# Performance work log

Measured on AMD Instinct MI355X. Metric: run time of the kernel, lower is better.

## Reference

```python
"""Interleaved hybrid decoder trunk: 2 layers, short gated conv mixer / chunked causal spatial-gating mixer, each followed by a causal ConvFFN.

Inputs:
  x          (BATCH, SEQ, D_MODEL) float32 residual stream
  parameters stacked per mixer type (A: short-conv layers, B: spatial-gating layers) and per layer for the FFN.
Output:
  (BATCH, SEQ, D_MODEL) float32, after the final RMSNorm.
"""
import jax, jax.numpy as jnp
from jax import lax

D_MODEL = 2048
BATCH = 2
SEQ = 8192
DEPTH = 2

N_MIXERS = 2
CONV_WIDTH = 3
CHUNK = 128
SG_GROUPS = 8
SG_WIDTH = D_MODEL
D_FF = 5632
RMS_EPS = 1e-5
N_A = (DEPTH + 1) // 2
N_B = DEPTH // 2


def rmsnorm(x, g):
    xf = x.astype(jnp.float32)
    inv = lax.rsqrt(jnp.mean(xf * xf, axis=-1, keepdims=True) + RMS_EPS)
    return (xf * inv).astype(x.dtype) * g


def causal_dwconv3(x, w):
    """Depthwise causal conv over positions. x: (B,S,C), w: (3,C); y[t] = w0 x[t-2] + w1 x[t-1] + w2 x[t]."""
    s = x.shape[1]
    xp = jnp.pad(x, ((0, 0), (CONV_WIDTH - 1, 0), (0, 0)))
    return xp[:, :s] * w[0] + xp[:, 1:s + 1] * w[1] + xp[:, 2:s + 2] * w[2]


def short_conv_mixer(h, w_in, w_conv, w_out):
    """y = W_out( B * conv3( C * xs ) ), [B, C, xs] = W_in h."""
    bcx = jnp.einsum('bsd,de->bse', h, w_in)
    gb, gc, xs = jnp.split(bcx, 3, axis=-1)
    y = gb * causal_dwconv3(gc * xs, w_conv)
    return jnp.einsum('bsd,de->bse', y, w_out)


def spatial_gating_mixer(h, w_in, v_norm, w_s, b_s, w_out):
    """gMLP spatial gating inside 128-position chunks, causal (lower-triangular W_s per head group)."""
    bsz, s, _ = h.shape
    z = jax.nn.gelu(jnp.einsum('bsd,de->bse', h, w_in))
    u, v = jnp.split(z, 2, axis=-1)
    v = rmsnorm(v, v_norm)
    n_chunks = s // CHUNK
    vr = v.reshape(bsz, n_chunks, CHUNK, SG_GROUPS, SG_WIDTH // SG_GROUPS)
    mask = jnp.tril(jnp.ones((CHUNK, CHUNK), dtype=w_s.dtype))
    ws = w_s * mask
    mixed = jnp.einsum('hts,bnshc->bnthc', ws, vr) + b_s.T[None, None, :, :, None]
    gate = mixed.reshape(bsz, s, SG_WIDTH)
    return jnp.einsum('bsd,de->bse', u * gate, w_out)


def conv_ffn(h, w_up, conv_w, conv_b, w_down):
    """Gated MLP with a causal depthwise conv between up-projection and activation."""
    up = jnp.einsum('bsd,df->bsf', h, w_up)
    up = causal_dwconv3(up, conv_w) + conv_b
    g, a = jnp.split(up, 2, axis=-1)
    return jnp.einsum('bsf,fd->bsd', jax.nn.silu(g) * a, w_down)


def setup_inputs(seed: int = 0) -> dict:
    key = jax.random.key(seed)
    ks = jax.random.split(key, 20)
    f32 = jnp.float32
    D = D_MODEL
    def nrm(k, shape, scale):
        return jax.random.normal(k, shape, f32) * scale
    def gain(k, shape):
        return 1.0 + 0.02 * jax.random.normal(k, shape, f32)
    return {
        "x": nrm(ks[0], (BATCH, SEQ, D), 1.0),
        "a_norm": gain(ks[1], (N_A, D)),
        "a_in": nrm(ks[2], (N_A, D, 3 * D), D ** -0.5),
        "a_conv": nrm(ks[3], (N_A, CONV_WIDTH, D), CONV_WIDTH ** -0.5),
        "a_out": nrm(ks[4], (N_A, D, D), D ** -0.5),
        "b_norm": gain(ks[5], (N_B, D)),
        "b_in": nrm(ks[6], (N_B, D, 2 * SG_WIDTH), D ** -0.5),
        "b_vnorm": gain(ks[7], (N_B, SG_WIDTH)),
        "b_ws": nrm(ks[8], (N_B, SG_GROUPS, CHUNK, CHUNK), CHUNK ** -0.5),
        "b_bs": gain(ks[9], (N_B, SG_GROUPS, CHUNK)),
        "b_out": nrm(ks[10], (N_B, SG_WIDTH, D), SG_WIDTH ** -0.5),
        "f_norm": gain(ks[11], (DEPTH, D)),
        "f_up": nrm(ks[12], (DEPTH, D, 2 * D_FF), D ** -0.5),
        "f_conv_w": nrm(ks[13], (DEPTH, CONV_WIDTH, 2 * D_FF), CONV_WIDTH ** -0.5),
        "f_conv_b": nrm(ks[14], (DEPTH, 2 * D_FF), 0.01),
        "f_down": nrm(ks[15], (DEPTH, D_FF, D), D_FF ** -0.5),
        "final_norm": gain(ks[16], (D,)),
    }


def reference(x, a_norm, a_in, a_conv, a_out, b_norm, b_in, b_vnorm, b_ws, b_bs, b_out,
              f_norm, f_up, f_conv_w, f_conv_b, f_down, final_norm):
    for i in range(DEPTH):
        j = i // N_MIXERS
        if i % N_MIXERS == 0:
            h = rmsnorm(x, a_norm[j])
            x = x + short_conv_mixer(h, a_in[j], a_conv[j], a_out[j])
        else:
            h = rmsnorm(x, b_norm[j])
            x = x + spatial_gating_mixer(h, b_in[j], b_vnorm[j], b_ws[j], b_bs[j], b_out[j])
        h = rmsnorm(x, f_norm[i])
        x = x + conv_ffn(h, f_up[i], f_conv_w[i], f_conv_b[i], f_down[i])
    return rmsnorm(x, final_norm)
```

## Files before the change

### kernel.hip

```cpp
#include <hip/hip_runtime.h>
#include <hip/hip_cooperative_groups.h>
#include <cstdio>
namespace cg = cooperative_groups;

#define LAS __attribute__((address_space(3)))
typedef unsigned short bf16_t;
typedef short bf16x8 __attribute__((ext_vector_type(8)));
typedef float f32x4 __attribute__((ext_vector_type(4)));
typedef unsigned u32x4 __attribute__((ext_vector_type(4)));
typedef unsigned u32x2 __attribute__((ext_vector_type(2)));

constexpr int DM = 2048, SEQ = 8192, MROWS = 16384, DFF = 5632, NUP = 11264, NAIN = 6144, NBIN = 4096;
constexpr float RMS_EPS = 1e-5f;
constexpr size_t MiB = 1u << 20;
constexpr size_t OFF_SS = 0;
constexpr size_t OFF_W_AIN = 1 * MiB;
constexpr size_t OFF_W_AOUT = OFF_W_AIN + 24 * MiB;
constexpr size_t OFF_W_UP0 = OFF_W_AOUT + 8 * MiB;
constexpr size_t OFF_W_DN0 = OFF_W_UP0 + 44 * MiB;
constexpr size_t OFF_W_BIN = OFF_W_DN0 + 22 * MiB;
constexpr size_t OFF_W_BOUT = OFF_W_BIN + 16 * MiB;
constexpr size_t OFF_W_UP1 = OFF_W_BOUT + 8 * MiB;
constexpr size_t OFF_W_DN1 = OFF_W_UP1 + 44 * MiB;
constexpr size_t OFF_XB = OFF_W_DN1 + 22 * MiB;
constexpr size_t OFF_BIG = OFF_XB + 64 * MiB;
constexpr size_t OFF_HALO = OFF_BIG + 352 * MiB;
constexpr size_t WS_NEED = OFF_HALO + 22 * MiB;

constexpr int LDS_BYTES = 132096;

__device__ __forceinline__ unsigned cvt_pk_bf16(float lo, float hi) { unsigned r; asm volatile("v_cvt_pk_bf16_f32 %0, %1, %2" : "=v"(r) : "v"(lo), "v"(hi)); return r; }
__device__ __forceinline__ float bf_lo(unsigned w) { return __uint_as_float(w << 16); }
__device__ __forceinline__ float bf_hi(unsigned w) { return __uint_as_float(w & 0xffff0000u); }
__device__ __forceinline__ float wave_sum(float v) {
#pragma unroll
    for (int o = 1; o < 64; o <<= 1) v += __shfl_xor(v, o);
    return v;
}
__device__ __forceinline__ float fast_rcp(float x) { return __builtin_amdgcn_rcpf(x); }
__device__ __forceinline__ float gelu_tanh(float x) {
    const float u = 0.7978845608028654f * (x + 0.044715f * x * x * x);
    return x * fast_rcp(1.0f + __builtin_amdgcn_exp2f(-2.8853900817779268f * u));
}
__device__ __forceinline__ float silu(float x) { return x * fast_rcp(1.0f + __builtin_amdgcn_exp2f(-1.4426950408889634f * x)); }
__device__ __forceinline__ float inv_rms(float ss) { return 1.0f / sqrtf(ss * (1.0f / DM) + RMS_EPS); }

constexpr int BM = 256, BK = 64, HALF = 128, HTB = HALF * BK * 2, NXCD = 8, WGM = 8;
__device__ __forceinline__ int lds_byte(int r, int c) { const int st = (r >> 4) * 2 + (c >> 5), rr = r & 15, cc = c & 31, ob = rr * 64 + cc * 2; return st * 1024 + (ob ^ (((ob >> 9) & 1) << 5)); }
__device__ __forceinline__ void stage_rc(int b, int& R, int& C) { const int st = b / 1024, sb = b % 1024, swz = sb ^ (((sb >> 9) & 1) << 5); R = (st >> 1) * 16 + swz / 64; C = (st & 1) * 32 + (swz % 64) / 2; }
__device__ __forceinline__ int perm32(int rho) { const int n = rho >> 4, i = rho & 15; return 8 * (i >> 2) + 4 * n + (i & 3); }

struct Unit { int pm, pn; };
struct StaticOrder {
    int nM, nN, nwg, G, c;
    __device__ void init(int M, int N, int G_, int c_) { nM = M / BM; nN = N / BM; nwg = nM * nN; G = G_; c = c_; }
    __device__ bool next(int i, Unit& u) const {
        const long L = (long)i * G + c; if (L >= nwg) return false;
        int wgid = (int)L; { const int q = nwg / NXCD, r = nwg % NXCD, xcd = wgid % NXCD, off = wgid / NXCD; wgid = (xcd < r ? xcd * (q + 1) : r * (q + 1) + (xcd - r) * q) + off; }
        const int nig = WGM * nN, gid = wgid / nig, fm = gid * WGM, gsz = (nM - fm) < WGM ? (nM - fm) : WGM;
        u.pm = fm + ((wgid % nig) % gsz); u.pn = (wgid % nig) / gsz; return true;
    }
};

template <int MODE> struct Epi {
    bf16_t* O; int ldo; const float* ss_in; float* ss_out; const float* base; float* outf; bf16_t* xb; bf16_t* halo;
    __device__ __forceinline__ void operator()(const f32x4 (&acc)[2][2][4][2], const Unit& u, int wr, int wc, int fr, int fq) const {
        const int row0 = u.pm * BM + wr * 64 + fr, col0 = u.pn * BM + wc * 32 + 8 * fq;
#pragma unroll
        for (int ai = 0; ai < 2; ++ai)
#pragma unroll
            for (int m = 0; m < 4; ++m) {
                const int row = row0 + ai * HALF + m * 16;
                if (MODE != 3) {
                    const float inv = inv_rms(ss_in[row]);
                    float sq = 0.f;
#pragma unroll
                    for (int bj = 0; bj < 2; ++bj) {
                        f32x4 v0 = acc[ai][bj][m][0] * inv, v1 = acc[ai][bj][m][1] * inv;
                        if (MODE == 2) {
#pragma unroll
                            for (int j = 0; j < 4; ++j) { v0[j] = gelu_tanh(v0[j]); v1[j] = gelu_tanh(v1[j]); sq += v0[j] * v0[j] + v1[j] * v1[j]; }
                        }
                        u32x4 w; w.x = cvt_pk_bf16(v0[0], v0[1]); w.y = cvt_pk_bf16(v0[2], v0[3]); w.z = cvt_pk_bf16(v1[0], v1[1]); w.w = cvt_pk_bf16(v1[2], v1[3]);
                        *(u32x4*)(O + (size_t)row * ldo + col0 + bj * HALF) = w;
                        if (MODE == 1) { if ((m & 1) && fr >= 14) *(u32x4*)(halo + (size_t)((row >> 5) * 2 + (fr - 14)) * NUP + col0 + bj * HALF) = w; }
                    }
                    if (MODE == 2) {
                        if (u.pn >= 8) { sq += __shfl_xor(sq, 16); sq += __shfl_xor(sq, 32); if (fq == 0) atomicAdd(ss_out + row, sq); }
                    }
                } else {
                    float sq = 0.f;
#pragma unroll
                    for (int bj = 0; bj < 2; ++bj) {
                        const size_t off = (size_t)row * DM + col0 + bj * HALF;
                        const f32x4 b0 = *(const f32x4*)(base + off), b1 = *(const f32x4*)(base + off + 4);
                        const f32x4 v0 = acc[ai][bj][m][0] + b0, v1 = acc[ai][bj][m][1] + b1;
                        *(f32x4*)(outf + off) = v0; *(f32x4*)(outf + off + 4) = v1;
                        u32x4 w; w.x = cvt_pk_bf16(v0[0], v0[1]); w.y = cvt_pk_bf16(v0[2], v0[3]); w.z = cvt_pk_bf16(v1[0], v1[1]); w.w = cvt_pk_bf16(v1[2], v1[3]);
                        *(u32x4*)(xb + off) = w;
#pragma unroll
                        for (int j = 0; j < 4; ++j) sq += v0[j] * v0[j] + v1[j] * v1[j];
                    }
                    sq += __shfl_xor(sq, 16); sq += __shfl_xor(sq, 32);
                    if (fq == 0) atomicAdd(ss_out + row, sq);
                }
            }
    }
};

template <class EpiT>
__device__ __forceinline__ void gemm_phase(LAS unsigned char* lds, const bf16_t* A, int lda, const bf16_t* Bt, int Mg, int N, int K, const EpiT& E) {
    const int tid = threadIdx.x, wid = __builtin_amdgcn_readfirstlane(tid >> 6), lane = tid & 63, wr = wid >> 2, wc = wid & 3, fr = lane & 15, fq = lane >> 4;
    const int nt = K / BK;
    StaticOrder S; S.init(Mg, N, (int)gridDim.x, (int)blockIdx.x);
    unsigned voffA[2], voffB[2];
#pragma unroll
    for (int i = 0; i < 2; ++i) { int R, C; stage_rc(tid * 16 + i * 8192, R, C); const int Rb = (R & ~31) + perm32(R & 31);
        voffA[i] = (unsigned)(R * lda + C) * 2u; voffB[i] = (unsigned)(Rb * K + C) * 2u; }
    const size_t kstep = (size_t)(BK * 2);
    const size_t hstepA = (size_t)HALF * lda * 2, hstepB = (size_t)HALF * K * 2;
    const size_t tstepA = 2 * hstepA, tstepB = 2 * hstepB;
    const unsigned ldsw = (unsigned)wid * 1024u;
    const int aoff = lds_byte(wr * 64 + fr, fq * 8), boff = lds_byte(wc * 32 + fr, fq * 8);
#define PG8_SA(b, h) (((b) * 2 + (h)) * HTB)
#define PG8_SB(b, h) ((4 + (b) * 2 + (h)) * HTB)
#define PG8_STAGE(bufoff, gbase, voff) do { _Pragma("unroll") for (int _i = 0; _i < 2; ++_i) \
        __builtin_amdgcn_global_load_lds((const unsigned*)((const char*)(gbase) + (voff)[_i]), (LAS unsigned*)(lds + (bufoff) + ldsw + _i * 8192), 16, 0, 0); } while (0)
#define PG8_LDA(dst, b, h) do { _Pragma("unroll") for (int m = 0; m < 4; ++m) _Pragma("unroll") for (int k = 0; k < 2; ++k) dst[m][k] = *(const LAS bf16x8*)(lds + PG8_SA(b, h) + aoff + m * 2048 + k * 1024); } while (0)
#define PG8_LDB(dst, b, h) do { _Pragma("unroll") for (int n = 0; n < 2; ++n) _Pragma("unroll") for (int k = 0; k < 2; ++k) dst[n][k] = *(const LAS bf16x8*)(lds + PG8_SB(b, h) + boff + n * 2048 + k * 1024); } while (0)
#define PG8_MMA(ai, bj, At, Bt_) do { __builtin_amdgcn_s_setprio(1); _Pragma("unroll") for (int m = 0; m < 4; ++m) _Pragma("unroll") for (int n = 0; n < 2; ++n) _Pragma("unroll") for (int k = 0; k < 2; ++k) \
        acc[ai][bj][m][n] = __builtin_amdgcn_mfma_f32_16x16x32_bf16(Bt_[n][k], At[m][k], acc[ai][bj][m][n], 0, 0, 0); __builtin_amdgcn_s_setprio(0); } while (0)
#define PG8_WAIT_V(n) asm volatile("s_waitcnt vmcnt(" #n ")" ::: "memory")
#define PG8_WAIT_L(n) asm volatile("s_waitcnt lgkmcnt(" #n ")" ::: "memory")
#define PG8_BAR __builtin_amdgcn_s_barrier()
#define PG8_SCHED __builtin_amdgcn_sched_barrier(0)
    Unit cur, nxt; int ui = 0;
    if (!S.next(0, cur)) return;
    f32x4 acc[2][2][4][2];
#pragma unroll
    for (int a = 0; a < 2; ++a)
#pragma unroll
        for (int b = 0; b < 2; ++b)
#pragma unroll
            for (int m = 0; m < 4; ++m)
#pragma unroll
                for (int n = 0; n < 2; ++n) acc[a][b][m][n] = (f32x4){0.f, 0.f, 0.f, 0.f};
    bf16x8 At[4][2], B0[2][2], B1[2][2];
    const char* cA = (const char*)A + (size_t)cur.pm * tstepA; const char* cB = (const char*)Bt + (size_t)cur.pn * tstepB;
    PG8_STAGE(PG8_SB(0, 0), cB, voffB); PG8_STAGE(PG8_SA(0, 0), cA, voffA); PG8_STAGE(PG8_SB(0, 1), cB + hstepB, voffB); PG8_STAGE(PG8_SA(0, 1), cA + hstepA, voffA);
    if (wr == 1) PG8_BAR;
    PG8_WAIT_V(4); PG8_BAR;
    PG8_STAGE(PG8_SB(1, 0), cB + kstep, voffB); PG8_STAGE(PG8_SA(1, 0), cA + kstep, voffA); PG8_STAGE(PG8_SB(1, 1), cB + hstepB + kstep, voffB);
    PG8_WAIT_V(6); PG8_BAR;
    for (;;) {
        const bool has_next = S.next(ui + 1, nxt);
        const char* nA = has_next ? (const char*)A + (size_t)nxt.pm * tstepA : cA; const char* nB = has_next ? (const char*)Bt + (size_t)nxt.pn * tstepB : cB;
        for (int t = 0; t < nt; t += 2) {
            const bool last = (t == nt - 2);
            const char* a1 = cA + (size_t)(t + 1) * kstep;
            const char* a2 = last ? nA : cA + (size_t)(t + 2) * kstep; const char* b2 = last ? nB : cB + (size_t)(t + 2) * kstep;
            const char* a3 = a2 + kstep; const char* b3 = b2 + kstep;
            PG8_LDB(B0, 0, 0); PG8_SCHED; PG8_LDA(At, 0, 0); PG8_STAGE(PG8_SA(1, 1), a1 + hstepA, voffA);
            PG8_WAIT_L(8); PG8_BAR; PG8_WAIT_L(0); PG8_MMA(0, 0, At, B0); PG8_BAR; PG8_SCHED;
            PG8_LDB(B1, 0, 1); PG8_STAGE(PG8_SB(0, 0), b2, voffB);
            PG8_BAR; PG8_WAIT_L(0); PG8_MMA(0, 1, At, B1); PG8_BAR;
            PG8_LDA(At, 0, 1); PG8_STAGE(PG8_SA(0, 0), a2, voffA);
            PG8_BAR; PG8_WAIT_L(0); PG8_MMA(1, 0, At, B0); PG8_BAR; PG8_SCHED;
            PG8_STAGE(PG8_SB(0, 1), b2 + hstepB, voffB);
            PG8_WAIT_V(6); PG8_BAR; PG8_MMA(1, 1, At, B1); PG8_BAR;
            PG8_LDB(B0, 1, 0); PG8_SCHED; PG8_LDA(At, 1, 0); PG8_STAGE(PG8_SA(0, 1), a2 + hstepA, voffA);
            PG8_WAIT_L(8); PG8_BAR; PG8_WAIT_L(0); PG8_MMA(0, 0, At, B0); PG8_BAR; PG8_SCHED;
            PG8_LDB(B1, 1, 1); PG8_STAGE(PG8_SB(1, 0), b3, voffB);
            PG8_BAR; PG8_WAIT_L(0); PG8_MMA(0, 1, At, B1); PG8_BAR;
            PG8_LDA(At, 1, 1); PG8_STAGE(PG8_SA(1, 0), a3, voffA);
            PG8_BAR; PG8_WAIT_L(0); PG8_MMA(1, 0, At, B0); PG8_BAR; PG8_SCHED;
            PG8_STAGE(PG8_SB(1, 1), b3 + hstepB, voffB);
            PG8_WAIT_V(6); PG8_BAR; PG8_MMA(1, 1, At, B1); PG8_BAR;
        }
        E(acc, cur, wr, wc, fr, fq);
        if (!has_next) break;
#pragma unroll
        for (int a = 0; a < 2; ++a)
#pragma unroll
            for (int b = 0; b < 2; ++b)
#pragma unroll
                for (int m = 0; m < 4; ++m)
#pragma unroll
                    for (int n = 0; n < 2; ++n) acc[a][b][m][n] = (f32x4){0.f, 0.f, 0.f, 0.f};
        cur = nxt; cA = nA; cB = nB; ++ui;
    }
    PG8_WAIT_V(0);
    if (wr == 0) PG8_BAR;
    PG8_BAR;
#undef PG8_SA
#undef PG8_SB
#undef PG8_STAGE
#undef PG8_LDA
#undef PG8_LDB
#undef PG8_MMA
#undef PG8_WAIT_V
#undef PG8_WAIT_L
#undef PG8_BAR
#undef PG8_SCHED
}

__device__ __forceinline__ void p0_transpose_item(const float* W, int K, int N, bf16_t* WT, const float* gain, LAS float* scr, int item, int lane) {
    const int nblk = N / 32, kb = item / nblk, nb = item % nblk, k0 = 64 * kb, n0 = 32 * nb;
#pragma unroll 8
    for (int i = 0; i < 32; ++i) { const int kk = 2 * i + (lane >> 5); const float gk = gain ? gain[k0 + kk] : 1.0f; scr[kk * 33 + (lane & 31)] = W[(size_t)(k0 + kk) * N + n0 + (lane & 31)] * gk; }
    asm volatile("s_waitcnt lgkmcnt(0)" ::: "memory");
    const int c = lane & 7;
#pragma unroll
    for (int j = 0; j < 4; ++j) { const int n = (lane >> 3) + 8 * j; const LAS float* s = scr + (8 * c) * 33 + n;
        u32x4 o; o.x = cvt_pk_bf16(s[0 * 33], s[1 * 33]); o.y = cvt_pk_bf16(s[2 * 33], s[3 * 33]); o.z = cvt_pk_bf16(s[4 * 33], s[5 * 33]); o.w = cvt_pk_bf16(s[6 * 33], s[7 * 33]);
        *(u32x4*)(WT + (size_t)(n0 + n) * K + k0 + 8 * c) = o; }
    asm volatile("s_waitcnt lgkmcnt(0)" ::: "memory");
}

struct Params { const float* in[17]; float* out; unsigned char* ws; };

__device__ __forceinline__ void phase0(const Params& p, LAS unsigned char* lds, int gw, int NGW, int wave, int lane) {
    unsigned char* ws = p.ws;
    LAS float* scr = (LAS float*)(lds + wave * 16384);
    constexpr int I_AIN = (DM / 64) * (NAIN / 32), I_SQ = (DM / 64) * (DM / 32), I_UP = (DM / 64) * (NUP / 32), I_DN = (DFF / 64) * (DM / 32), I_BIN = (DM / 64) * (NBIN / 32);
    constexpr int NITEMS = I_AIN + 2 * I_SQ + 2 * I_UP + 2 * I_DN + I_BIN;
    for (int it = gw; it < NITEMS; it += NGW) {
        int r = it;
        if (r < I_AIN) { p0_transpose_item(p.in[2], DM, NAIN, (bf16_t*)(ws + OFF_W_AIN), p.in[1], scr, r, lane); continue; } r -= I_AIN;
        if (r < I_SQ) { p0_transpose_item(p.in[4], DM, DM, (bf16_t*)(ws + OFF_W_AOUT), nullptr, scr, r, lane); continue; } r -= I_SQ;
        if (r < I_UP) { p0_transpose_item(p.in[12], DM, NUP, (bf16_t*)(ws + OFF_W_UP0), p.in[11], scr, r, lane); continue; } r -= I_UP;
        if (r < I_DN) { p0_transpose_item(p.in[15], DFF, DM, (bf16_t*)(ws + OFF_W_DN0), nullptr, scr, r, lane); continue; } r -= I_DN;
        if (r < I_BIN) { p0_transpose_item(p.in[6], DM, NBIN, (bf16_t*)(ws + OFF_W_BIN), p.in[5], scr, r, lane); continue; } r -= I_BIN;
        if (r < I_SQ) { p0_transpose_item(p.in[10], DM, DM, (bf16_t*)(ws + OFF_W_BOUT), nullptr, scr, r, lane); continue; } r -= I_SQ;
        if (r < I_UP) { p0_transpose_item(p.in[12] + (size_t)DM * NUP, DM, NUP, (bf16_t*)(ws + OFF_W_UP1), p.in[11] + DM, scr, r, lane); continue; } r -= I_UP;
        p0_transpose_item(p.in[15] + (size_t)DFF * DM, DFF, DM, (bf16_t*)(ws + OFF_W_DN1), nullptr, scr, r, lane);
    }
    float* ss = (float*)(ws + OFF_SS);
    bf16_t* xb = (bf16_t*)(ws + OFF_XB);
    for (int m = gw; m < MROWS; m += NGW) {
        const f32x4* xr = (const f32x4*)(p.in[0] + (size_t)m * DM) + lane;
        f32x4 v[8]; float s = 0.f;
#pragma unroll
        for (int j = 0; j < 8; ++j) { v[j] = xr[64 * j]; s += (v[j][0] * v[j][0] + v[j][1] * v[j][1]) + (v[j][2] * v[j][2] + v[j][3] * v[j][3]); }
        s = wave_sum(s);
        u32x2* o = (u32x2*)(xb + (size_t)m * DM) + lane;
#pragma unroll
        for (int j = 0; j < 8; ++j) { u32x2 w; w.x = cvt_pk_bf16(v[j][0], v[j][1]); w.y = cvt_pk_bf16(v[j][2], v[j][3]); o[64 * j] = w; }
        if (lane == 0) ss[m] = s;
    }
    for (int i = gw * 64 + lane; i < 5 * MROWS; i += NGW * 64) ss[MROWS + i] = 0.f;
}

__device__ __forceinline__ void phase_mixA(bf16_t* bcx, const float* cw, int gw, int NGW, int lane) {
    for (int it = gw; it < (MROWS / 32) * 4; it += NGW) {
        const int seg = it >> 2, cb = it & 3, t0 = seg * 32, j = cb * 512 + lane * 8;
        float w0[8], w1[8], w2[8], pm2[8], pm1[8];
#pragma unroll
        for (int q = 0; q < 2; ++q) { const f32x4 a = *(const f32x4*)(cw + j + 4 * q), b = *(const f32x4*)(cw + DM + j + 4 * q), c = *(const f32x4*)(cw + 2 * DM + j + 4 * q);
#pragma unroll
            for (int e = 0; e < 4; ++e) { w0[4 * q + e] = a[e]; w1[4 * q + e] = b[e]; w2[4 * q + e] = c[e]; } }
        if ((t0 & (SEQ - 1)) == 0) {
#pragma unroll
            for (int e = 0; e < 8; ++e) { pm2[e] = 0.f; pm1[e] = 0.f; }
        } else {
            const bf16_t* r2 = bcx + (size_t)(t0 - 2) * NAIN + j; const bf16_t* r1 = bcx + (size_t)(t0 - 1) * NAIN + j;
            const u32x4 c2 = *(const u32x4*)(r2 + DM), x2 = *(const u32x4*)(r2 + 2 * DM), c1 = *(const u32x4*)(r1 + DM), x1 = *(const u32x4*)(r1 + 2 * DM);
#pragma unroll
            for (int e = 0; e < 4; ++e) { pm2[2 * e] = bf_lo(c2[e]) * bf_lo(x2[e]); pm2[2 * e + 1] = bf_hi(c2[e]) * bf_hi(x2[e]); pm1[2 * e] = bf_lo(c1[e]) * bf_lo(x1[e]); pm1[2 * e + 1] = bf_hi(c1[e]) * bf_hi(x1[e]); }
        }
#pragma unroll 4
        for (int r = 0; r < 32; ++r) {
            bf16_t* rp = bcx + (size_t)(t0 + r) * NAIN + j;
            const u32x4 gb = *(const u32x4*)rp, gc = *(const u32x4*)(rp + DM), xs = *(const u32x4*)(rp + 2 * DM);
            float y[8];
#pragma unroll
            for (int e = 0; e < 4; ++e) {
                const float p0 = bf_lo(gc[e]) * bf_lo(xs[e]), p1 = bf_hi(gc[e]) * bf_hi(xs[e]);
                y[2 * e] = bf_lo(gb[e]) * (w0[2 * e] * pm2[2 * e] + w1[2 * e] * pm1[2 * e] + w2[2 * e] * p0);
                y[2 * e + 1] = bf_hi(gb[e]) * (w0[2 * e + 1] * pm2[2 * e + 1] + w1[2 * e + 1] * pm1[2 * e + 1] + w2[2 * e + 1] * p1);
                pm2[2 * e] = pm1[2 * e]; pm2[2 * e + 1] = pm1[2 * e + 1]; pm1[2 * e] = p0; pm1[2 * e + 1] = p1;
            }
            u32x4 w; w.x = cvt_pk_bf16(y[0], y[1]); w.y = cvt_pk_bf16(y[2], y[3]); w.z = cvt_pk_bf16(y[4], y[5]); w.w = cvt_pk_bf16(y[6], y[7]);
            *(u32x4*)rp = w;
        }
    }
}

__device__ __forceinline__ void phase_ffn_act(bf16_t* up, const bf16_t* halo, const float* cw, const float* cbias, int gw, int NGW, int lane) {
    for (int it = gw; it < (MROWS / 32) * 11; it += NGW) {
        const int seg = it / 11, cb = it - seg * 11, t0 = seg * 32, j = cb * 512 + lane * 8;
        float wg0[8], wg1[8], wg2[8], wa0[8], wa1[8], wa2[8], bg[8], ba[8], g2[8], g1[8], a2[8], a1[8];
#pragma unroll
        for (int q = 0; q < 2; ++q) {
            const f32x4 x0 = *(const f32x4*)(cw + j + 4 * q), x1 = *(const f32x4*)(cw + NUP + j + 4 * q), x2 = *(const f32x4*)(cw + 2 * NUP + j + 4 * q);
            const f32x4 y0 = *(const f32x4*)(cw + DFF + j + 4 * q), y1 = *(const f32x4*)(cw + NUP + DFF + j + 4 * q), y2 = *(const f32x4*)(cw + 2 * NUP + DFF + j + 4 * q);
            const f32x4 b0 = *(const f32x4*)(cbias + j + 4 * q), b1 = *(const f32x4*)(cbias + DFF + j + 4 * q);
#pragma unroll
            for (int e = 0; e < 4; ++e) { wg0[4 * q + e] = x0[e]; wg1[4 * q + e] = x1[e]; wg2[4 * q + e] = x2[e]; wa0[4 * q + e] = y0[e]; wa1[4 * q + e] = y1[e]; wa2[4 * q + e] = y2[e]; bg[4 * q + e] = b0[e]; ba[4 * q + e] = b1[e]; }
        }
        if ((t0 & (SEQ - 1)) == 0) {
#pragma unroll
            for (int e = 0; e < 8; ++e) { g2[e] = 0.f; g1[e] = 0.f; a2[e] = 0.f; a1[e] = 0.f; }
        } else {
            const bf16_t* h2 = halo + (size_t)((seg - 1) * 2) * NUP + j; const bf16_t* h1 = h2 + NUP;
            const u32x4 G2 = *(const u32x4*)h2, A2 = *(const u32x4*)(h2 + DFF), G1 = *(const u32x4*)h1, A1 = *(const u32x4*)(h1 + DFF);
#pragma unroll
            for (int e = 0; e < 4; ++e) { g2[2 * e] = bf_lo(G2[e]); g2[2 * e + 1] = bf_hi(G2[e]); a2[2 * e] = bf_lo(A2[e]); a2[2 * e + 1] = bf_hi(A2[e]);
                g1[2 * e] = bf_lo(G1[e]); g1[2 * e + 1] = bf_hi(G1[e]); a1[2 * e] = bf_lo(A1[e]); a1[2 * e + 1] = bf_hi(A1[e]); }
        }
#pragma unroll 4
        for (int r = 0; r < 32; ++r) {
            bf16_t* rp = up + (size_t)(t0 + r) * NUP + j;
            const u32x4 Gv = *(const u32x4*)rp, Av = *(const u32x4*)(rp + DFF);
            float y[8];
#pragma unroll
            for (int e = 0; e < 8; ++e) {
                const float gcur = (e & 1) ? bf_hi(Gv[e >> 1]) : bf_lo(Gv[e >> 1]);
                const float acur = (e & 1) ? bf_hi(Av[e >> 1]) : bf_lo(Av[e >> 1]);
                const float cgv = wg0[e] * g2[e] + wg1[e] * g1[e] + wg2[e] * gcur + bg[e];
                const float cav = wa0[e] * a2[e] + wa1[e] * a1[e] + wa2[e] * acur + ba[e];
                y[e] = silu(cgv) * cav;
                g2[e] = g1[e]; g1[e] = gcur; a2[e] = a1[e]; a1[e] = acur;
            }
            u32x4 w; w.x = cvt_pk_bf16(y[0], y[1]); w.y = cvt_pk_bf16(y[2], y[3]); w.z = cvt_pk_bf16(y[4], y[5]); w.w = cvt_pk_bf16(y[6], y[7]);
            *(u32x4*)rp = w;
        }
    }
}

__device__ __forceinline__ void phase_sg(LAS unsigned char* lds, bf16_t* z, const float* wsp, const float* bs, const float* gv, const float* ssv) {
    constexpr int LP = 136;
    LAS bf16_t* As = (LAS bf16_t*)lds;
    LAS bf16_t* Vt = (LAS bf16_t*)(lds + 128 * LP * 2);
    const int tid = threadIdx.x, wid = tid >> 6, lane = tid & 63, fr = lane & 15, fq = lane >> 4, tb = wid >> 2, cb = wid & 3;
    for (int it = blockIdx.x; it < (MROWS / 128) * 8; it += gridDim.x) {
        const int n = it >> 3, h = it & 7, r0 = n * 128, c0 = h * 256;
        {
            const int s4 = (tid & 31) * 4; float iv[4];
#pragma unroll
            for (int i = 0; i < 4; ++i) iv[i] = inv_rms(ssv[r0 + s4 + i]);
#pragma unroll
            for (int i2 = 0; i2 < 8; ++i2) { const int t = (tid >> 5) + i2 * 16; const f32x4 w = *(const f32x4*)(wsp + (size_t)(h * 128 + t) * 128 + s4);
                float a[4];
#pragma unroll
                for (int i = 0; i < 4; ++i) a[i] = (s4 + i <= t) ? w[i] * iv[i] : 0.f;
                u32x2 o; o.x = cvt_pk_bf16(a[0], a[1]); o.y = cvt_pk_bf16(a[2], a[3]);
                *(LAS u32x2*)(As + t * LP + s4) = o; }
        }
#pragma unroll
        for (int i2 = 0; i2 < 8; ++i2) {
            const int q = i2 * 512 + tid, s = q & 127, cc = q >> 7;
            const u32x4 v = *(const u32x4*)(z + (size_t)(r0 + s) * NBIN + DM + c0 + cc * 8);
#pragma unroll
            for (int i = 0; i < 4; ++i) { Vt[(cc * 8 + 2 * i) * LP + s] = (bf16_t)(v[i] & 0xffffu); Vt[(cc * 8 + 2 * i + 1) * LP + s] = (bf16_t)(v[i] >> 16); }
        }
        __syncthreads();
        f32x4 acc[4][4];
#pragma unroll
        for (int mi = 0; mi < 4; ++mi)
#pragma unroll
            for (int ni = 0; ni < 4; ++ni) acc[mi][ni] = (f32x4){0.f, 0.f, 0.f, 0.f};
#pragma unroll
        for (int ks = 0; ks < 4; ++ks) {
            bf16x8 a[4], b[4];
#pragma unroll
            for (int mi = 0; mi < 4; ++mi) a[mi] = *(const LAS bf16x8*)(As + (tb * 64 + mi * 16 + fr) * LP + ks * 32 + fq * 8);
#pragma unroll
            for (int ni = 0; ni < 4; ++ni) b[ni] = *(const LAS bf16x8*)(Vt + (cb * 64 + ni * 16 + fr) * LP + ks * 32 + fq * 8);
#pragma unroll
            for (int mi = 0; mi < 4; ++mi)
#pragma unroll
                for (int ni = 0; ni < 4; ++ni) acc[mi][ni] = __builtin_amdgcn_mfma_f32_16x16x32_bf16(b[ni], a[mi], acc[mi][ni], 0, 0, 0);
        }
#pragma unroll
        for (int mi = 0; mi < 4; ++mi) {
            const int t = tb * 64 + mi * 16 + fr; const float bias = bs[h * 128 + t];
#pragma unroll
            for (int ni = 0; ni < 4; ++ni) {
                const int c = cb * 64 + ni * 16 + 4 * fq;
                const f32x4 g = *(const f32x4*)(gv + c0 + c);
                bf16_t* up = z + (size_t)(r0 + t) * NBIN + c0 + c;
                const u32x2 uu = *(const u32x2*)up;
                const float o0 = bf_lo(uu.x) * (g[0] * acc[mi][ni][0] + bias), o1 = bf_hi(uu.x) * (g[1] * acc[mi][ni][1] + bias);
                const float o2 = bf_lo(uu.y) * (g[2] * acc[mi][ni][2] + bias), o3 = bf_hi(uu.y) * (g[3] * acc[mi][ni][3] + bias);
                u32x2 o; o.x = cvt_pk_bf16(o0, o1); o.y = cvt_pk_bf16(o2, o3);
                *(u32x2*)up = o;
            }
        }
        __syncthreads();
    }
}

__device__ __forceinline__ void phase_final(float* out, const float* ss, const float* g, int gw, int NGW, int lane) {
    for (int m = gw; m < MROWS; m += NGW) {
        const float inv = inv_rms(ss[m]);
        f32x4* xr = (f32x4*)(out + (size_t)m * DM) + lane; const f32x4* gr = (const f32x4*)g + lane;
#pragma unroll
        for (int j = 0; j < 8; ++j) { const f32x4 v = xr[64 * j]; const f32x4 gg = gr[64 * j]; xr[64 * j] = (v * inv) * gg; }
    }
}

__global__ void __launch_bounds__(512, 2) fwd_megakernel(Params p) {
    extern __shared__ __attribute__((aligned(16))) unsigned char lds_raw[];
    LAS unsigned char* lds = (LAS unsigned char*)lds_raw;
    cg::grid_group grid = cg::this_grid();
    const int tid = threadIdx.x, lane = tid & 63, wave = __builtin_amdgcn_readfirstlane(tid >> 6);
    const int gw = blockIdx.x * 8 + wave, NGW = gridDim.x * 8;
    unsigned char* ws = p.ws;
    float* ss = (float*)(ws + OFF_SS);
    float *ss0 = ss, *ss1 = ss + MROWS, *ss2 = ss + 2 * MROWS, *ssv = ss + 3 * MROWS, *ss3 = ss + 4 * MROWS, *ss4 = ss + 5 * MROWS;
    bf16_t* xb = (bf16_t*)(ws + OFF_XB);
    bf16_t* big = (bf16_t*)(ws + OFF_BIG);
    bf16_t* halo = (bf16_t*)(ws + OFF_HALO);
    float* out = p.out;

    phase0(p, lds, gw, NGW, wave, lane);
    grid.sync();
    { Epi<0> E{big, NAIN, ss0, nullptr, nullptr, nullptr, nullptr, nullptr};
      gemm_phase(lds, xb, DM, (const bf16_t*)(ws + OFF_W_AIN), MROWS, NAIN, DM, E); }
    grid.sync();
    phase_mixA(big, p.in[3], gw, NGW, lane);
    grid.sync();
    { Epi<3> E{nullptr, 0, nullptr, ss1, p.in[0], out, xb, nullptr};
      gemm_phase(lds, big, NAIN, (const bf16_t*)(ws + OFF_W_AOUT), MROWS, DM, DM, E); }
    grid.sync();
    { Epi<1> E{big, NUP, ss1, nullptr, nullptr, nullptr, nullptr, halo};
      gemm_phase(lds, xb, DM, (const bf16_t*)(ws + OFF_W_UP0), MROWS, NUP, DM, E); }
    grid.sync();
    phase_ffn_act(big, halo, p.in[13], p.in[14], gw, NGW, lane);
    grid.sync();
    { Epi<3> E{nullptr, 0, nullptr, ss2, out, out, xb, nullptr};
      gemm_phase(lds, big, NUP, (const bf16_t*)(ws + OFF_W_DN0), MROWS, DM, DFF, E); }
    grid.sync();
    { Epi<2> E{big, NBIN, ss2, ssv, nullptr, nullptr, nullptr, nullptr};
      gemm_phase(lds, xb, DM, (const bf16_t*)(ws + OFF_W_BIN), MROWS, NBIN, DM, E); }
    grid.sync();
    phase_sg(lds, big, p.in[8], p.in[9], p.in[7], ssv);
    grid.sync();
    { Epi<3> E{nullptr, 0, nullptr, ss3, out, out, xb, nullptr};
      gemm_phase(lds, big, NBIN, (const bf16_t*)(ws + OFF_W_BOUT), MROWS, DM, DM, E); }
    grid.sync();
    { Epi<1> E{big, NUP, ss3, nullptr, nullptr, nullptr, nullptr, halo};
      gemm_phase(lds, xb, DM, (const bf16_t*)(ws + OFF_W_UP1), MROWS, NUP, DM, E); }
    grid.sync();
    phase_ffn_act(big, halo, p.in[13] + 3 * NUP, p.in[14] + NUP, gw, NGW, lane);
    grid.sync();
    { Epi<3> E{nullptr, 0, nullptr, ss4, out, out, xb, nullptr};
      gemm_phase(lds, big, NUP, (const bf16_t*)(ws + OFF_W_DN1), MROWS, DM, DFF, E); }
    grid.sync();
    phase_final(out, ss4, p.in[16], gw, NGW, lane);
}

extern "C" void kernel_launch(void* const* d_in, const int* in_sizes, int n_in, void* d_out, int out_size, void* d_ws, size_t ws_size, hipStream_t stream) {
    static int grid_blocks = 0;
    if (grid_blocks == 0) {
        if (n_in != 17 || out_size != MROWS * DM || ws_size < WS_NEED) { fprintf(stderr, "kernel_launch: unexpected problem (n_in %d out %d ws %zu need %zu)\n", n_in, out_size, ws_size, (size_t)WS_NEED); grid_blocks = -1; return; }
        int dev = 0, cus = 0, per_cu = 0;
        hipGetDevice(&dev);
        hipDeviceGetAttribute(&cus, hipDeviceAttributeMultiprocessorCount, dev);
        if (hipFuncSetAttribute((const void*)fwd_megakernel, hipFuncAttributeMaxDynamicSharedMemorySize, LDS_BYTES) != hipSuccess) { fprintf(stderr, "kernel_launch: hipFuncSetAttribute failed\n"); grid_blocks = -1; return; }
        if (hipOccupancyMaxActiveBlocksPerMultiprocessor(&per_cu, (const void*)fwd_megakernel, 512, LDS_BYTES) != hipSuccess || per_cu < 1) { fprintf(stderr, "kernel_launch: occupancy query gave %d\n", per_cu); per_cu = 1; }
        (void)hipGetLastError();
        grid_blocks = cus * per_cu;
    }
    if (grid_blocks < 0) return;
    Params p{};
    for (int i = 0; i < 17; ++i) p.in[i] = (const float*)d_in[i];
    p.out = (float*)d_out; p.ws = (unsigned char*)d_ws;
    void* args[] = {&p};
    hipError_t e = hipLaunchCooperativeKernel((const void*)fwd_megakernel, dim3(grid_blocks), dim3(512), args, LDS_BYTES, stream);
    if (e != hipSuccess) fprintf(stderr, "cooperative launch failed: %s (grid %d)\n", hipGetErrorString(e), grid_blocks);
}
```

Measured before the change: 3.978 ms.

## Replace cooperative grid syncs with hierarchical per-XCD atomic barrier

```diff
diff --git a/kernel.hip b/kernel.hip
--- a/kernel.hip
+++ b/kernel.hip
@@ -14,6 +14,7 @@
 constexpr float RMS_EPS = 1e-5f;
 constexpr size_t MiB = 1u << 20;
 constexpr size_t OFF_SS = 0;
+constexpr size_t OFF_BAR = 512 * 1024;
 constexpr size_t OFF_W_AIN = 1 * MiB;
 constexpr size_t OFF_W_AOUT = OFF_W_AIN + 24 * MiB;
 constexpr size_t OFF_W_UP0 = OFF_W_AOUT + 8 * MiB;
@@ -44,6 +45,68 @@
 }
 __device__ __forceinline__ float silu(float x) { return x * fast_rcp(1.0f + __builtin_amdgcn_exp2f(-1.4426950408889634f * x)); }
 __device__ __forceinline__ float inv_rms(float ss) { return 1.0f / sqrtf(ss * (1.0f / DM) + RMS_EPS); }
+
+
+#define XB_TMO      128
+#define XB_XCNT(j)  (256  + 64 * (j))
+#define XB_XSUB(j)  (1280 + 64 * (j))
+#define XB_XGEN(j)  (2304 + 64 * (j))
+#define XB_TOP      3328
+#define XB_TOPGEN   3392
+#define XCD_BAR_WORDS 3456
+#define XB_SPIN_CAP (1u << 22)
+__device__ __forceinline__ unsigned xb_ld(unsigned* p)              { return __hip_atomic_load(p, __ATOMIC_RELAXED, __HIP_MEMORY_SCOPE_AGENT); }
+__device__ __forceinline__ unsigned xb_add(unsigned* p, unsigned v) { return __hip_atomic_fetch_add(p, v, __ATOMIC_RELAXED, __HIP_MEMORY_SCOPE_AGENT); }
+__device__ __forceinline__ unsigned xb_xcc_id() { return (unsigned)__builtin_amdgcn_s_getreg((3 << 11) | 20) & 0xFu; }
+#define XB_SPIN(cond, bar) do { unsigned _sp = 0; while (cond) { __builtin_amdgcn_s_sleep(1); \
+    if ((++_sp & 255u) == 0u) { if (xb_ld(&(bar)[XB_TMO])) break; if (_sp > XB_SPIN_CAP) { atomicAdd(&(bar)[XB_TMO], 1u); break; } } } } while (0)
+struct XcdBarrier { unsigned* bar; unsigned x; volatile LAS unsigned* st; };
+__device__ __forceinline__ XcdBarrier xcd_barrier_post(unsigned* bar, volatile LAS unsigned* st) {
+    XcdBarrier b; b.bar = bar; b.x = xb_xcc_id(); b.st = st;
+    if (threadIdx.x == 0) (void)xb_add(&bar[XB_XCNT(b.x)], 1u);
+    return b;
+}
+__device__ __forceinline__ void xcd_barrier_complete(unsigned* bar, unsigned x, unsigned& nloc, unsigned& nx) {
+    const unsigned G = gridDim.x * gridDim.y * gridDim.z;
+    unsigned sum, cnt, mine, sp = 0u;
+    for (;;) {
+        sum = 0u; cnt = 0u; mine = 0u;
+#pragma unroll
+        for (unsigned j = 0; j < 16; ++j) { const unsigned c = xb_ld(&bar[XB_XCNT(j)]); sum += c; cnt += (c > 0u) ? 1u : 0u; mine = (j == x) ? c : mine; }
+        if (sum == G) break;
+        __builtin_amdgcn_s_sleep(1);
+        if ((++sp & 255u) == 0u) { if (xb_ld(&bar[XB_TMO])) break; if (sp > XB_SPIN_CAP) { atomicAdd(&bar[XB_TMO], 1u); break; } }
+    }
+    nloc = mine > 0u ? mine : 1u; nx = cnt > 0u ? cnt : 1u;
+}
+__device__ __forceinline__ void xcd_barrier(const XcdBarrier& b) {
+    asm volatile("s_waitcnt vmcnt(0)" ::: "memory");
+    __syncthreads();
+    if (threadIdx.x == 0) {
+        unsigned* bar = b.bar;
+        __builtin_amdgcn_s_waitcnt(0);
+        unsigned nloc = b.st[0], nx = b.st[1];
+        if (nloc == 0u) { xcd_barrier_complete(bar, b.x, nloc, nx); b.st[0] = nloc; b.st[1] = nx; }
+        const unsigned old = xb_add(&bar[XB_XSUB(b.x)], 1u);
+        const unsigned gen = old / nloc;
+        if (old + 1u == (gen + 1u) * nloc) {
+            __builtin_amdgcn_fence(__ATOMIC_RELEASE, "agent");
+            asm volatile("s_waitcnt vmcnt(0)" ::: "memory");
+            const unsigned og = xb_add(&bar[XB_TOP], 1u);
+            const unsigned tg = og / nx;
+            if (og + 1u == (tg + 1u) * nx) xb_add(&bar[XB_TOPGEN], 1u);
+            else XB_SPIN(xb_ld(&bar[XB_TOPGEN]) == tg, bar);
+            __builtin_amdgcn_fence(__ATOMIC_ACQUIRE, "agent");
+            xb_add(&bar[XB_XGEN(b.x)], 1u);
+            asm volatile("s_waitcnt vmcnt(0)" ::: "memory");
+        } else {
+            XB_SPIN(xb_ld(&bar[XB_XGEN(b.x)]) == gen, bar);
+            __builtin_amdgcn_fence(__ATOMIC_ACQUIRE, "agent");
+            asm volatile("s_waitcnt vmcnt(0)" ::: "memory");
+        }
+    }
+    __syncthreads();
+}
 
 constexpr int BM = 256, BK = 64, HALF = 128, HTB = HALF * BK * 2, NXCD = 8, WGM = 8;
 __device__ __forceinline__ int lds_byte(int r, int c) { const int st = (r >> 4) * 2 + (c >> 5), rr = r & 15, cc = c & 31, ob = rr * 64 + cc * 2; return st * 1024 + (ob ^ (((ob >> 9) & 1) << 5)); }
@@ -206,7 +269,7 @@
 
 __device__ __forceinline__ void p0_transpose_item(const float* W, int K, int N, bf16_t* WT, const float* gain, LAS float* scr, int item, int lane) {
     const int nblk = N / 32, kb = item / nblk, nb = item % nblk, k0 = 64 * kb, n0 = 32 * nb;
-#pragma unroll 8
+#pragma unroll
     for (int i = 0; i < 32; ++i) { const int kk = 2 * i + (lane >> 5); const float gk = gain ? gain[k0 + kk] : 1.0f; scr[kk * 33 + (lane & 31)] = W[(size_t)(k0 + kk) * N + n0 + (lane & 31)] * gk; }
     asm volatile("s_waitcnt lgkmcnt(0)" ::: "memory");
     const int c = lane & 7;
@@ -248,6 +311,7 @@
         for (int j = 0; j < 8; ++j) { u32x2 w; w.x = cvt_pk_bf16(v[j][0], v[j][1]); w.y = cvt_pk_bf16(v[j][2], v[j][3]); o[64 * j] = w; }
         if (lane == 0) ss[m] = s;
     }
+    if (gw < 8) { unsigned* bw = (unsigned*)(ws + OFF_BAR); for (int i = gw * 64 + lane; i < 3456; i += 512) bw[i] = 0u; }
     for (int i = gw * 64 + lane; i < 5 * MROWS; i += NGW * 64) ss[MROWS + i] = 0.f;
 }
 
@@ -414,40 +478,44 @@
     bf16_t* halo = (bf16_t*)(ws + OFF_HALO);
     float* out = p.out;
 
+    volatile LAS unsigned* bst = (volatile LAS unsigned*)(lds + 131072);
+    if (tid < 2) bst[tid] = 0u;
     phase0(p, lds, gw, NGW, wave, lane);
     grid.sync();
+    const XcdBarrier xbar = xcd_barrier_post((unsigned*)(ws + OFF_BAR), bst);
+#define GSYNC() xcd_barrier(xbar)
     { Epi<0> E{big, NAIN, ss0, nullptr, nullptr, nullptr, nullptr, nullptr};
       gemm_phase(lds, xb, DM, (const bf16_t*)(ws + OFF_W_AIN), MROWS, NAIN, DM, E); }
-    grid.sync();
+    GSYNC();
     phase_mixA(big, p.in[3], gw, NGW, lane);
-    grid.sync();
+    GSYNC();
     { Epi<3> E{nullptr, 0, nullptr, ss1, p.in[0], out, xb, nullptr};
       gemm_phase(lds, big, NAIN, (const bf16_t*)(ws + OFF_W_AOUT), MROWS, DM, DM, E); }
-    grid.sync();
+    GSYNC();
     { Epi<1> E{big, NUP, ss1, nullptr, nullptr, nullptr, nullptr, halo};
       gemm_phase(lds, xb, DM, (const bf16_t*)(ws + OFF_W_UP0), MROWS, NUP, DM, E); }
-    grid.sync();
+    GSYNC();
     phase_ffn_act(big, halo, p.in[13], p.in[14], gw, NGW, lane);
-    grid.sync();
+    GSYNC();
     { Epi<3> E{nullptr, 0, nullptr, ss2, out, out, xb, nullptr};
       gemm_phase(lds, big, NUP, (const bf16_t*)(ws + OFF_W_DN0), MROWS, DM, DFF, E); }
-    grid.sync();
+    GSYNC();
     { Epi<2> E{big, NBIN, ss2, ssv, nullptr, nullptr, nullptr, nullptr};
       gemm_phase(lds, xb, DM, (const bf16_t*)(ws + OFF_W_BIN), MROWS, NBIN, DM, E); }
-    grid.sync();
+    GSYNC();
     phase_sg(lds, big, p.in[8], p.in[9], p.in[7], ssv);
-    grid.sync();
+    GSYNC();
     { Epi<3> E{nullptr, 0, nullptr, ss3, out, out, xb, nullptr};
       gemm_phase(lds, big, NBIN, (const bf16_t*)(ws + OFF_W_BOUT), MROWS, DM, DM, E); }
-    grid.sync();
+    GSYNC();
     { Epi<1> E{big, NUP, ss3, nullptr, nullptr, nullptr, nullptr, halo};
       gemm_phase(lds, xb, DM, (const bf16_t*)(ws + OFF_W_UP1), MROWS, NUP, DM, E); }
-    grid.sync();
+    GSYNC();
     phase_ffn_act(big, halo, p.in[13] + 3 * NUP, p.in[14] + NUP, gw, NGW, lane);
-    grid.sync();
+    GSYNC();
     { Epi<3> E{nullptr, 0, nullptr, ss4, out, out, xb, nullptr};
       gemm_phase(lds, big, NUP, (const bf16_t*)(ws + OFF_W_DN1), MROWS, DM, DFF, E); }
-    grid.sync();
+    GSYNC();
     phase_final(out, ss4, p.in[16], gw, NGW, lane);
 }
 
```

Result: faster. 3.850 ms (-3.2%).
